# Kernel optimization log

Hardware: AMD Instinct MI355X
Metric: run time of the kernel (lower is better)

The kernel has to match this reference:

```python
import jax, jax.numpy as jnp
from jax import lax
import numpy as np

D_MODEL = 1024
BATCH = 4
SEQ = 8192
DEPTH = 4
DEC_BATCH = 32
DEC_SEQ = 16
PAST_LEN = 2048

CHUNK = 64
Q_BLOCK = 128
SB_BLOCK = 128
A_HEADS = 4
A_NOPE = 64
A_ROPE = 32
A_V = 128
A_KV_RANK = 256
ROPE_THETA = 10000.0
B_HEADS = 4
B_HEAD_DIM = 64
FORGET_BIAS_INIT = 2.0
C_HEADS = 4
C_HEAD_DIM = 64

A_WIDTH = A_HEADS * A_V
B_WIDTH = B_HEADS * B_HEAD_DIM
C_WIDTH = C_HEADS * C_HEAD_DIM
D_MIX = A_WIDTH + B_WIDTH + C_WIDTH
A_SCALE = (A_NOPE + A_ROPE) ** -0.5
B_SCALE = B_HEAD_DIM ** -0.5
C_SCALE = C_HEAD_DIM ** -0.5
IN_SIZES = (A_HEADS * A_NOPE, A_HEADS * A_ROPE, A_KV_RANK, A_ROPE,
            B_WIDTH, B_WIDTH, B_WIDTH, B_HEADS,
            C_WIDTH, C_WIDTH, C_WIDTH, D_MIX)
IN_COLS = int(sum(IN_SIZES))
IN_SPLITS = tuple(int(v) for v in np.cumsum(IN_SIZES)[:-1])
GROUP_SPLITS = (A_WIDTH, A_WIDTH + B_WIDTH)
NORM_EPS = 1e-6
NEG_INF = -1e30


def rmsnorm(x, g):
    xf = x.astype(jnp.float32)
    y = xf * lax.rsqrt(jnp.mean(xf * xf, axis=-1, keepdims=True) + NORM_EPS)
    return (y * g.astype(jnp.float32)).astype(x.dtype)


def rope(x, pos):
    half = x.shape[-1] // 2
    inv = ROPE_THETA ** (-jnp.arange(half, dtype=jnp.float32) / half)
    ang = pos.astype(jnp.float32)[:, None] * inv[None, :]
    ang = ang.reshape((ang.shape[0],) + (1,) * (x.ndim - 3) + (half,))
    cos, sin = jnp.cos(ang), jnp.sin(ang)
    xf = x.astype(jnp.float32)
    x1, x2 = xf[..., :half], xf[..., half:]
    return jnp.concatenate([x1 * cos - x2 * sin, x1 * sin + x2 * cos], axis=-1).astype(x.dtype)


def exclusive_suffix_sum(lk):
    L = lk.shape[-1]
    nk = -(-L // SB_BLOCK)
    pad = nk * SB_BLOCK - L
    lkp = jnp.pad(lk, ((0, 0), (0, 0), (0, 0), (0, pad))).reshape(lk.shape[:3] + (nk, SB_BLOCK))
    idx = jnp.arange(SB_BLOCK)
    tri = (idx[:, None] > idx[None, :]).astype(lk.dtype)
    within = jnp.einsum('bhqnj,js->bhqns', lkp, tri)
    bidx = jnp.arange(nk)
    btri = (bidx[:, None] > bidx[None, :]).astype(lk.dtype)
    later = jnp.einsum('bhqm,mn->bhqn', jnp.sum(lkp, axis=-1), btri)
    return (within + later[..., None]).reshape(lk.shape[:3] + (nk * SB_BLOCK,))[..., :L]


def project(h, pos, w_in, kv_norm, forget_bias):
    B, T, _ = h.shape
    (a_qn, a_qr, a_ckv, a_kr, b_q, b_k, b_v, b_f,
     c_q, c_k, c_v, gate) = jnp.split(h @ w_in, IN_SPLITS, axis=-1)
    a_qn = a_qn.reshape(B, T, A_HEADS, A_NOPE)
    a_qr = rope(a_qr.reshape(B, T, A_HEADS, A_ROPE), pos)
    a_ckv = rmsnorm(a_ckv, kv_norm)
    a_kr = rope(a_kr, pos)
    b_q = b_q.reshape(B, T, B_HEADS, B_HEAD_DIM)
    b_k = b_k.reshape(B, T, B_HEADS, B_HEAD_DIM)
    b_v = b_v.reshape(B, T, B_HEADS, B_HEAD_DIM)
    b_logf = jax.nn.log_sigmoid(b_f.astype(jnp.float32) + forget_bias.astype(jnp.float32))
    c_q = c_q.reshape(B, T, C_HEADS, C_HEAD_DIM)
    c_k = c_k.reshape(B, T, C_HEADS, C_HEAD_DIM)
    c_v = c_v.reshape(B, T, C_HEADS, C_HEAD_DIM)
    return (a_qn, a_qr, a_ckv, a_kr, b_q, b_k, b_v, b_logf, c_q, c_k, c_v, gate)


def attend_block(queries, keys, q_pos, k_pos):
    a_qn, a_qr, b_q, b_Fq, c_q = queries
    a_k, a_kr, a_v, b_k, b_v, b_Fk, c_k, c_v = keys
    B, Tq = a_qn.shape[0], a_qn.shape[1]
    s = (jnp.einsum('bqhd,bkhd->bhqk', a_qn, a_k)
         + jnp.einsum('bqhr,bkr->bhqk', a_qr, a_kr)).astype(jnp.float32)
    chunk_ok = (k_pos[None, :] // CHUNK) <= (q_pos[:, None] // CHUNK)
    p = jax.nn.softmax(jnp.where(chunk_ok, s, NEG_INF), axis=-1)
    o_a = jnp.einsum('bhqk,bkhd->bqhd', p.astype(a_v.dtype), a_v)
    causal = k_pos[None, :] <= q_pos[:, None]
    decay = jnp.transpose(b_Fq, (0, 2, 1))[:, :, :, None] - jnp.transpose(b_Fk, (0, 2, 1))[:, :, None, :]
    s = jnp.einsum('bqhd,bkhd->bhqk', b_q, b_k).astype(jnp.float32) + decay
    p = jax.nn.softmax(jnp.where(causal, s, NEG_INF), axis=-1)
    o_b = jnp.einsum('bhqk,bkhd->bqhd', p.astype(b_v.dtype), b_v)
    strict = k_pos[None, :] < q_pos[:, None]
    z = jnp.einsum('bqhd,bkhd->bhqk', c_q, c_k).astype(jnp.float32)
    log_keep = jnp.where(strict, jax.nn.log_sigmoid(-z), 0.0)
    log_after = exclusive_suffix_sum(log_keep)
    w = jnp.exp(jnp.where(strict, z + log_keep + log_after, NEG_INF))
    o_c = jnp.einsum('bhqk,bkhd->bqhd', w.astype(c_v.dtype), c_v)
    return jnp.concatenate([o_a.reshape(B, Tq, A_WIDTH), o_b.reshape(B, Tq, B_WIDTH),
                            o_c.reshape(B, Tq, C_WIDTH)], axis=-1)


def merge_groups(o, gate, out_norm, w_out):
    oa, ob, oc = jnp.split(o, GROUP_SPLITS, axis=-1)
    ga, gb, gc = jnp.split(out_norm, GROUP_SPLITS, axis=-1)
    normed = jnp.concatenate([rmsnorm(oa, ga), rmsnorm(ob, gb), rmsnorm(oc, gc)], axis=-1)
    return (normed * jax.nn.silu(gate)) @ w_out


def layer(x, pos, past, norm_pre, norm_post, w_in, kv_norm, w_uk, w_uv, forget_bias, out_norm, w_out):
    B, T, _ = x.shape
    h = rmsnorm(x, norm_pre)
    (a_qn, a_qr, a_ckv, a_kr, b_q, b_k, b_v, b_logf,
     c_q, c_k, c_v, gate) = project(h, pos, w_in, kv_norm, forget_bias)
    rows = (a_ckv, a_kr, b_k, b_v, b_logf, c_k, c_v)
    if past is None:
        full = rows
        k_pos = pos
    else:
        full = tuple(jnp.concatenate([pc.astype(r.dtype), r], axis=1) for pc, r in zip(past, rows))
        k_pos = jnp.arange(full[0].shape[1], dtype=jnp.int32)
    f_ckv, f_kr, f_bk, f_bv, f_logf, f_ck, f_cv = full
    a_k = jnp.einsum('bkr,rhd->bkhd', f_ckv, w_uk)
    a_v = jnp.einsum('bkr,rhd->bkhd', f_ckv, w_uv)
    F = lax.cumsum(f_logf.astype(jnp.float32), axis=1)
    Fq = F[:, F.shape[1] - T:]
    keys = (a_k, f_kr, a_v, f_bk, f_bv, F, f_ck, f_cv)
    queries = (a_qn * A_SCALE, a_qr * A_SCALE, b_q * B_SCALE, Fq, c_q * C_SCALE)
    if past is None:
        outs = []
        for i in range(T // Q_BLOCK):
            q0, q1 = i * Q_BLOCK, (i + 1) * Q_BLOCK
            outs.append(attend_block(tuple(t[:, q0:q1] for t in queries),
                                     tuple(t[:, :q1] for t in keys), pos[q0:q1], k_pos[:q1]))
        o = jnp.concatenate(outs, axis=1)
    else:
        o = attend_block(queries, keys, pos, k_pos)
    y = merge_groups(o, gate, out_norm, w_out)
    return x + rmsnorm(y, norm_post), rows


def setup_inputs(seed: int = 0) -> dict:
    key = jax.random.key(seed)
    ks = jax.random.split(key, 20)
    f32 = jnp.float32
    nrm = lambda k, shape, scale=1.0: scale * jax.random.normal(k, shape, f32)
    return {
        'x_prompt': nrm(ks[0], (BATCH, SEQ, D_MODEL)),
        'x_sample': nrm(ks[1], (DEC_BATCH, DEC_SEQ, D_MODEL)),
        'cache_mla_ckv': nrm(ks[2], (DEPTH, DEC_BATCH, PAST_LEN, A_KV_RANK)),
        'cache_mla_kpe': nrm(ks[3], (DEPTH, DEC_BATCH, PAST_LEN, A_ROPE)),
        'cache_fox_k': nrm(ks[4], (DEPTH, DEC_BATCH, PAST_LEN, B_HEADS, B_HEAD_DIM)),
        'cache_fox_v': nrm(ks[5], (DEPTH, DEC_BATCH, PAST_LEN, B_HEADS, B_HEAD_DIM)),
        'cache_fox_logf': jax.nn.log_sigmoid(FORGET_BIAS_INIT + nrm(ks[6], (DEPTH, DEC_BATCH, PAST_LEN, B_HEADS))),
        'cache_sb_k': nrm(ks[7], (DEPTH, DEC_BATCH, PAST_LEN, C_HEADS, C_HEAD_DIM)),
        'cache_sb_v': nrm(ks[8], (DEPTH, DEC_BATCH, PAST_LEN, C_HEADS, C_HEAD_DIM)),
        'norm_pre': 1.0 + nrm(ks[9], (DEPTH, D_MODEL), 0.05),
        'norm_post': 1.0 + nrm(ks[10], (DEPTH, D_MODEL), 0.05),
        'w_in': nrm(ks[11], (DEPTH, D_MODEL, IN_COLS), D_MODEL ** -0.5),
        'mla_kv_norm': 1.0 + nrm(ks[12], (DEPTH, A_KV_RANK), 0.05),
        'mla_w_uk': nrm(ks[13], (DEPTH, A_KV_RANK, A_HEADS, A_NOPE), A_KV_RANK ** -0.5),
        'mla_w_uv': nrm(ks[14], (DEPTH, A_KV_RANK, A_HEADS, A_V), A_KV_RANK ** -0.5),
        'fox_forget_bias': FORGET_BIAS_INIT + nrm(ks[15], (DEPTH, B_HEADS), 0.1),
        'out_norm': 1.0 + nrm(ks[16], (DEPTH, D_MIX), 0.05),
        'w_out': nrm(ks[17], (DEPTH, D_MIX, D_MODEL), D_MIX ** -0.5),
    }


def reference(x_prompt, x_sample, cache_mla_ckv, cache_mla_kpe, cache_fox_k, cache_fox_v,
              cache_fox_logf, cache_sb_k, cache_sb_v, norm_pre, norm_post, w_in, mla_kv_norm,
              mla_w_uk, mla_w_uv, fox_forget_bias, out_norm, w_out):
    past_len = cache_mla_ckv.shape[2]
    pos_p = jnp.arange(x_prompt.shape[1], dtype=jnp.int32)
    pos_s = past_len + jnp.arange(x_sample.shape[1], dtype=jnp.int32)
    xp, xs = x_prompt, x_sample
    rows_p, rows_s = [], []
    for l in range(DEPTH):
        wl = (norm_pre[l], norm_post[l], w_in[l], mla_kv_norm[l], mla_w_uk[l], mla_w_uv[l],
              fox_forget_bias[l], out_norm[l], w_out[l])
        xp, rp = layer(xp, pos_p, None, *wl)
        past = (cache_mla_ckv[l], cache_mla_kpe[l], cache_fox_k[l], cache_fox_v[l],
                cache_fox_logf[l], cache_sb_k[l], cache_sb_v[l])
        xs, rs = layer(xs, pos_s, past, *wl)
        rows_p.append(rp)
        rows_s.append(rs)
    st = lambda rows, i: jnp.stack([r[i] for r in rows], axis=0)
    return (xp, xs,
            st(rows_p, 0), st(rows_p, 1), st(rows_p, 2), st(rows_p, 3), st(rows_p, 4), st(rows_p, 5), st(rows_p, 6),
            st(rows_s, 0), st(rows_s, 1), st(rows_s, 2), st(rows_s, 3), st(rows_s, 4), st(rows_s, 5), st(rows_s, 6))
```

## Files before the change

kernel.hip:

```cpp
#include <hip/hip_runtime.h>
#include <cstdio>
#include <cstdint>
namespace pg8 {
#define PG8_LAS __attribute__((address_space(3)))
typedef unsigned short bf16_t;
typedef short bf16x8 __attribute__((ext_vector_type(8)));
typedef float f32x4 __attribute__((ext_vector_type(4)));
typedef unsigned u32x4 __attribute__((ext_vector_type(4)));
constexpr int BM = 256, BK = 64, HALF = 128, HTB = HALF * BK * 2  , STAGE_BYTES = 8 * HTB, NXCD = 8, WGM = 8;

__host__ __device__ __forceinline__ int lds_byte(int r, int c) { const int st = (r >> 4) * 2 + (c >> 5), rr = r & 15, cc = c & 31, ob = rr * 64 + cc * 2; return st * 1024 + (ob ^ (((ob >> 9) & 1) << 5)); }
__host__ __device__ __forceinline__ void stage_rc(int b, int& R, int& C) { const int st = b / 1024, sb = b % 1024, swz = sb ^ (((sb >> 9) & 1) << 5); R = (st >> 1) * 16 + swz / 64; C = (st & 1) * 32 + (swz % 64) / 2; }
__host__ __device__ __forceinline__ int perm32(int rho) { const int n = rho >> 4, i = rho & 15; return 8 * (i >> 2) + 4 * n + (i & 3); }

struct Unit { int pm, pn; };
struct Gemm { const bf16_t* A; const bf16_t* Bt; int M, N, K; };

struct StaticOrder {
    int nM, nN, nwg, G, c;
    __host__ __device__ void init(int M, int N, int G_, int c_) { nM = M / BM; nN = N / BM; nwg = nM * nN; G = G_; c = c_; }
    __host__ __device__ bool next(int i, Unit& u) const {
        const long L = (long)i * G + c; if (L >= nwg) return false;
        int wgid = (int)L; { const int q = nwg / NXCD, r = nwg % NXCD, xcd = wgid % NXCD, off = wgid / NXCD; wgid = (xcd < r ? xcd * (q + 1) : r * (q + 1) + (xcd - r) * q) + off; }
        const int nig = WGM * nN, gid = wgid / nig, fm = gid * WGM, gsz = (nM - fm) < WGM ? (nM - fm) : WGM;
// ... 792 lines not shown
        if (TYPE != 2) { const float lt = half_swap_sum(lrun); inv = 1.0f / lt; }
        float ssq = 0.f;
#pragma unroll
        for (int d = 0; d < NDB; ++d)
#pragma unroll
            for (int i = 0; i < 16; ++i) { o[d][i] *= inv; ssq += o[d][i] * o[d][i]; }
        ssq = half_swap_sum(ssq);
        const bool rowok = 32 * wid + r32 < nq;
        if (rowok) {
            if (hh == 0) WSP(float, WS_SS)[(size_t)qrow * 12 + TYPE * 4 + h] = ssq;
            const int col0 = (TYPE == 0 ? 0 : TYPE == 1 ? 512 : 768) + h * DV + 4 * hh;
#pragma unroll
            for (int d = 0; d < NDB; ++d) { u32x2 gw[4];
#pragma unroll
                for (int g = 0; g < 4; ++g) gw[g] = *(const u32x2*)(WSP(const bf16_t, WS_GATE) + (size_t)qrow * D + col0 + 32 * d + 8 * g);
#pragma unroll
                for (int g = 0; g < 4; ++g) { u32x2 w; w.x = cvtpk(o[d][4 * g] * bf_lo(gw[g].x), o[d][4 * g + 1] * bf_hi(gw[g].x)); w.y = cvtpk(o[d][4 * g + 2] * bf_lo(gw[g].y), o[d][4 * g + 3] * bf_hi(gw[g].y));
                    *(u32x2*)(WSP(bf16_t, WS_OP) + (size_t)qrow * D + col0 + 32 * d + 8 * g) = w; } }
        }
    }
#undef ATT_LOAD
#undef ATT_STORE
}

template <int TYPE>
__device__ __forceinline__ void attn_pp(unsigned char* ws, LAS unsigned char* lds, int l, int qrow0, int krow0, int qpos0, int h) {
    constexpr int DQK = TYPE == 0 ? 96 : 64, DV = TYPE == 0 ? 128 : 64, NS = DQK / 16, NDB = DV / 32;
    constexpr int KP = TYPE == 0 ? 208 : 144, VP = TYPE == 0 ? 320 : 192;
    constexpr int KBYTES = 64 * KP, VBYTES = 64 * VP, OFF_V = 3 * KBYTES, OFF_F = OFF_V + 3 * VBYTES, OFF_FLAG = OFF_F + 3 * 256;
    const int tid = fresh_tid(), lane = tid & 63, wid = __builtin_amdgcn_readfirstlane(tid >> 6), r32 = lane & 31, hh = lane >> 5;
    const bool lag = wid >= 4;
    const int qrow = qrow0 + 32 * wid + r32, qpos = qpos0 + 32 * wid + r32, qp_lo = qpos0 + 32 * wid, qp_hi = qp_lo + 31;
    const int jmax = (qpos0 + 255) >> 6;
    const int wjmax = TYPE == 0 ? (qp_lo >> 6) : TYPE == 1 ? (qp_hi >> 6) : ((qp_hi - 1) >> 6);
    constexpr bool ASC = (TYPE == 0);
#define PP_T(i) (ASC ? (i) : jmax - (i))
    const size_t Kg = TYPE == 0 ? WS_KA : TYPE == 1 ? WS_KB : WS_KC, Vg = TYPE == 0 ? WS_VA : TYPE == 1 ? WS_VB : WS_VC;
    constexpr int NKC = TYPE == 0 ? 2 : 1, NVC = TYPE == 0 ? 2 : 1;
    unsigned ksrc[NKC]; int kdst[NKC]; unsigned vsrc[NVC]; int vdst[NVC];
#pragma unroll
    for (int r = 0; r < NKC; ++r) {
        if (TYPE == 0) {
            if (r == 0) { const int row = tid >> 3, c = tid & 7; ksrc[r] = (unsigned)(WS_KA + ((size_t)(krow0 + row) * 256 + h * 64 + c * 8) * 2); kdst[r] = row * KP + c * 16; }
            else { const int row = (tid & 255) >> 2, c = tid & 3; ksrc[r] = (unsigned)(kr_off(l) + ((size_t)(krow0 + row) * 32 + c * 8) * 2); kdst[r] = row * KP + 128 + c * 16; } }
        else { const int row = tid >> 3, c = tid & 7; ksrc[r] = (unsigned)(Kg + ((size_t)(krow0 + row) * 256 + h * 64 + c * 8) * 2); kdst[r] = row * KP + c * 16; }
    }
#pragma unroll
    for (int r = 0; r < NVC; ++r) {
        if (TYPE == 0) { const int row = tid >> 4, c = tid & 15; vsrc[r] = (unsigned)(WS_VA + ((size_t)(krow0 + row) * 512 + h * 128 + c * 8) * 2); vdst[r] = row * VP + c * 16; }
        else { const int row = tid >> 3, c = tid & 7; vsrc[r] = (unsigned)(Vg + ((size_t)(krow0 + row) * 256 + h * 64 + c * 8) * 2); vdst[r] = row * VP + c * 16; }
    }
    constexpr unsigned kstepA = 64u * 256u * 2u, kstepR = 64u * 32u * 2u, vstep = 64u * (TYPE == 0 ? 512u : 256u) * 2u;
    u32x4 kreg[NKC], vreg[NVC]; float freg = 0.f;
#define PP_KLOAD(j) do { _Pragma("unroll") for (int r_ = 0; r_ < NKC; ++r_) kreg[r_] = *(const u32x4*)(ws + (ksrc[r_] + (unsigned)(j) * (r_ == 1 ? kstepR : kstepA))); \
        if (TYPE == 1) freg = WSP(const float, WS_FB)[(size_t)(krow0 + 64 * (j) + lane) * 4 + h]; } while (0)
#define PP_VLOAD(j) do { _Pragma("unroll") for (int r_ = 0; r_ < NVC; ++r_) vreg[r_] = *(const u32x4*)((ws + (size_t)r_ * 32 * 1024) + (vsrc[0] + (unsigned)(j) * vstep)); } while (0)
#define PP_KSTORE(sl) do { LAS unsigned char* kb_ = lds + (sl) * KBYTES; \
        _Pragma("unroll") for (int r_ = 0; r_ < NKC; ++r_) *(LAS u32x4*)(kb_ + kdst[r_]) = kreg[r_]; \
        if (TYPE == 1) ((LAS float*)(lds + OFF_F))[(sl) * 64 + lane] = freg; } while (0)
#define PP_VSTORE(sl) do { LAS unsigned char* vb_ = lds + OFF_V + (sl) * VBYTES; \
        _Pragma("unroll") for (int r_ = 0; r_ < NVC; ++r_) *(LAS u32x4*)(vb_ + vdst[0] + r_ * 32 * VP) = vreg[r_]; } while (0)
    bf16x8 qf[NS];
    { const bf16_t* qp = TYPE == 0 ? WSP(const bf16_t, WS_QA) + (size_t)qrow * 384 + h * 96 : (TYPE == 1 ? WSP(const bf16_t, WS_QB) : WSP(const bf16_t, WS_QC)) + (size_t)qrow * 256 + h * 64;
#pragma unroll
      for (int s = 0; s < NS; ++s) qf[s] = *(const bf16x8*)(qp + 16 * s + 8 * hh); }
    float fq = 0.f; if (TYPE == 1) fq = WSP(const float, WS_FB)[(size_t)(krow0 + qpos) * 4 + h];
    float bound = INFINITY;
    if (TYPE == 1) {
        float qn = 0.f;
#pragma unroll
        for (int s = 0; s < NS; ++s)
#pragma unroll
            for (int e = 0; e < 8; ++e) { const float x = __uint_as_float((unsigned)(unsigned short)qf[s][e] << 16); qn += x * x; }
        qn = half_swap_sum(qn);
        const unsigned* km = WSP(const unsigned, WS_CTL) + CW_KMAX + ((l * 4 + krow0 / PT) * 4 + h) * 2;
        bound = sqrtf(qn * (__uint_as_float(km[0]) + __uint_as_float(km[1]))) * 1.02f + 1.0f;
    }
    f32x16 o[NDB];
#pragma unroll
    for (int d = 0; d < NDB; ++d)
#pragma unroll
        for (int i = 0; i < 16; ++i) o[d][i] = 0.f;
    float mrun = 0.f, lrun = 0.f, carry = 0.f; bool wdone = false, pend = false, brk = false;
    float cin = (TYPE == 1) ? fq : 0.f;
    LAS unsigned* flags = (LAS unsigned*)(lds + OFF_FLAG);
    const int pir = (r32 & ~12) | ((r32 & 4) << 1) | ((r32 & 8) >> 1);
    const int krd = pir * KP + 16 * hh;
    const int vrd = (8 * hh + ((lane & 15) >> 2)) * VP + 32 * ((lane >> 4) & 1) + 8 * (lane & 3);
    f32x16 s0, s1; bf16x8 pk[4];
#pragma unroll
    for (int i = 0; i < 16; ++i) { s0[i] = cin; s1[i] = cin; }
#pragma unroll
    for (int i = 0; i < 4; ++i) pk[i] = (bf16x8){0, 0, 0, 0, 0, 0, 0, 0};
#define PP_KRD(sl) do { const LAS unsigned char* Kb_ = lds + (sl) * KBYTES; \
        _Pragma("unroll") for (int s = 0; s < NS; ++s) { kf0[s] = *(const LAS bf16x8*)(Kb_ + krd + 32 * s); kf1[s] = *(const LAS bf16x8*)(Kb_ + krd + 32 * KP + 32 * s); } } while (0)
#define PP_QKM() do { __builtin_amdgcn_sched_barrier(0); \
        _Pragma("unroll") for (int s = 0; s < NS; ++s) { s0 = MFMA32(kf0[s], qf[s], s0); s1 = MFMA32(kf1[s], qf[s], s1); } \
        __builtin_amdgcn_sched_barrier(0); } while (0)
#define PP_VRD(sl, d) do { const LAS unsigned char* Vb_ = lds + OFF_V + (sl) * VBYTES; \
        _Pragma("unroll") for (int ks = 0; ks < 4; ++ks) { vl[d][ks] = tr_rd(Vb_ + vrd + (16 * ks) * VP + 64 * (d)); vh[d][ks] = tr_rd(Vb_ + vrd + (16 * ks + 4) * VP + 64 * (d)); } } while (0)
#define PP_PVM(d) do { _Pragma("unroll") for (int ks = 0; ks < 4; ++ks) { const bf16x8 vf = __builtin_shufflevector(vl[d][ks], vh[d][ks], 0, 1, 2, 3, 4, 5, 6, 7); o[d] = MFMA32(vf, pk[ks], o[d]); } } while (0)
    PP_KLOAD(PP_T(0)); PP_VLOAD(PP_T(0)); PP_KSTORE(0); PP_VSTORE(0);
    PP_KLOAD(PP_T(1)); PP_KSTORE(1);
    PP_KLOAD(PP_T(2)); PP_VLOAD(PP_T(1));
    __syncthreads();
    if (PP_T(0) <= wjmax) { bf16x8 kf0[NS], kf1[NS]; PP_KRD(0); PP_QKM(); }
    if (lag) __syncthreads();
    int c = 0;
    for (int it = 0; it <= jmax; ++it) {
        const int j = PP_T(it), jn = PP_T(it + 1);
        const int c1 = c == 2 ? 0 : c + 1, c2 = c1 == 2 ? 0 : c1 + 1;
        bf16x8 kf0[NS], kf1[NS];
        s16x4 vl[NDB][4], vh[NDB][4];
        __syncthreads();
        if (TYPE != 0 && !lag && it > 0) { const u32x4 f0 = *(const LAS u32x4*)(flags + 8 * ((j + 1) & 1)), f1 = *(const LAS u32x4*)(flags + 8 * ((j + 1) & 1) + 4);
            const unsigned all = f0.x & f0.y & f0.z & f0.w & f1.x & f1.y & f1.z & f1.w; if (__builtin_amdgcn_readfirstlane(all)) { brk = true; break; } }
        PP_KSTORE(c2); PP_VSTORE(c1);
        const bool doq = it < jmax && jn <= wjmax && !wdone;
        PP_KRD(c1);
        { const int ik = it + 3 <= jmax ? it + 3 : jmax, iv = it + 2 <= jmax ? it + 2 : jmax; PP_KLOAD(PP_T(ik)); PP_VLOAD(PP_T(iv)); }
        if (j <= wjmax && !wdone) {
            const int kb0 = 64 * j + 8 * hh;
            const bool need_mask = TYPE == 0 ? false : TYPE == 1 ? (64 * j + 63 > qp_lo) : (64 * j + 63 >= qp_lo);
            if (TYPE != 2) {
                if (TYPE == 1) { const LAS float* F = (const LAS float*)(lds + OFF_F) + c * 64 + 8 * hh;
#pragma unroll
                    for (int a = 0; a < 2; ++a) { const f32x4 f0 = *(const LAS f32x4*)(F + 16 * a), f1 = *(const LAS f32x4*)(F + 16 * a + 4), g0 = *(const LAS f32x4*)(F + 32 + 16 * a), g1 = *(const LAS f32x4*)(F + 32 + 16 * a + 4);
#pragma unroll
                        for (int e = 0; e < 4; ++e) { s0[8 * a + e] -= f0[e]; s0[8 * a + 4 + e] -= f1[e]; s1[8 * a + e] -= g0[e]; s1[8 * a + 4 + e] -= g1[e]; } } }
                if (need_mask) {
#pragma unroll
                    for (int i = 0; i < 16; ++i) { const int k0 = kb0 + 16 * (i >> 3) + (i & 7), k1 = k0 + 32;
                        s0[i] = (k0 <= qpos) ? s0[i] : -INFINITY; s1[i] = (k1 <= qpos) ? s1[i] : -INFINITY; } }
#define MX3(a, b, c) __builtin_fmaxf(__builtin_fmaxf((a), (b)), (c))
                float rm;
                { const float t0 = MX3(s0[0], s0[1], s0[2]), t1 = MX3(s0[3], s0[4], s0[5]), t2 = MX3(s0[6], s0[7], s0[8]), t3 = MX3(s0[9], s0[10], s0[11]), t4 = MX3(s0[12], s0[13], s0[14]),
                              t5 = MX3(s1[0], s1[1], s1[2]), t6 = MX3(s1[3], s1[4], s1[5]), t7 = MX3(s1[6], s1[7], s1[8]), t8 = MX3(s1[9], s1[10], s1[11]), t9 = MX3(s1[12], s1[13], s1[14]);
                  const float u0 = MX3(t0, t1, t2), u1 = MX3(t3, t4, t5), u2 = MX3(t6, t7, t8), u3 = MX3(t9, s0[15], s1[15]); rm = __builtin_fmaxf(MX3(u0, u1, u2), u3); }
#undef MX3
                rm = half_swap_max(rm);
                const bool first = ASC ? (it == 0) : (j == wjmax);
                if (first || __any(rm > 8.0f)) {
                    const float dl = first ? rm : fmaxf(rm, 0.f);
                    mrun += dl;
#pragma unroll
                    for (int i = 0; i < 16; ++i) { s0[i] -= dl; s1[i] -= dl; }
                    cin = (TYPE == 1 ? fq : 0.f) - mrun;
                    if (!first) { const float f = __builtin_amdgcn_exp2f(-dl); lrun *= f;
#pragma unroll
                        for (int d = 0; d < NDB; ++d)
#pragma unroll
                            for (int i = 0; i < 16; ++i) o[d][i] *= f; }
                }
                f32x2_t ls2 = {0.f, 0.f};
#pragma unroll
                for (int i = 0; i < 16; ++i) { s0[i] = __builtin_amdgcn_exp2f(s0[i]); s1[i] = __builtin_amdgcn_exp2f(s1[i]); }
#pragma unroll
                for (int i = 0; i < 16; i += 2) { ls2 += (f32x2_t){s0[i], s0[i + 1]}; ls2 += (f32x2_t){s1[i], s1[i + 1]}; }
                lrun += ls2[0] + ls2[1];
                if (TYPE == 1 && j > 0) { const float fnext = ((const LAS float*)(lds + OFF_F))[c1 * 64 + 63]; wdone = __all(bound + (fq - fnext) - mrun < EXIT_LOG2); }
            } else {
                f32x16 lk0, lk1;
#pragma unroll
                for (int i = 0; i < 16; ++i) {
                    const float z0 = s0[i], z1 = s1[i];
                    const float sp0 = fmaxf(z0, 0.f) + __builtin_amdgcn_logf(1.0f + __builtin_amdgcn_exp2f(-fabsf(z0))), sp1 = fmaxf(z1, 0.f) + __builtin_amdgcn_logf(1.0f + __builtin_amdgcn_exp2f(-fabsf(z1)));
                    lk0[i] = -sp0; lk1[i] = -sp1; s0[i] = z0 - sp0; s1[i] = z1 - sp1; }
                if (need_mask) {
#pragma unroll
                    for (int i = 0; i < 16; ++i) { const int k0 = kb0 + 16 * (i >> 3) + (i & 7), k1 = k0 + 32; const bool ok0 = k0 < qpos, ok1 = k1 < qpos;
                        lk0[i] = ok0 ? lk0[i] : 0.f; lk1[i] = ok1 ? lk1[i] : 0.f; s0[i] = ok0 ? s0[i] : -INFINITY; s1[i] = ok1 ? s1[i] : -INFINITY; } }
                f32x16 sf0, sf1; float gt[4];
#pragma unroll
                for (int a = 0; a < 2; ++a) { float r0 = 0.f, r1 = 0.f;
#pragma unroll
                    for (int e = 7; e >= 0; --e) { sf0[8 * a + e] = r0; r0 += lk0[8 * a + e]; sf1[8 * a + e] = r1; r1 += lk1[8 * a + e]; }
                    gt[a] = r0; gt[2 + a] = r1; }
                float pt[4], gs[4];
#pragma unroll
                for (int cc = 0; cc < 4; ++cc) pt[cc] = __shfl_xor(gt[cc], 32);
                float later = 0.f;
#pragma unroll
                for (int cc = 3; cc >= 0; --cc) { gs[cc] = later + (hh == 0 ? pt[cc] : 0.f); later += gt[cc] + pt[cc]; }
#pragma unroll
                for (int i = 0; i < 16; ++i) { s0[i] = __builtin_amdgcn_exp2f(s0[i] + sf0[i] + gs[i >> 3] + carry); s1[i] = __builtin_amdgcn_exp2f(s1[i] + sf1[i] + gs[2 + (i >> 3)] + carry); }
                carry += later;
                wdone = __all(carry < EXIT_LOG2);
            }
            pk[0] = pack8(s0, 0); pk[1] = pack8(s0, 8); pk[2] = pack8(s1, 0); pk[3] = pack8(s1, 8); pend = true;
#pragma unroll
            for (int i = 0; i < 16; ++i) { s0[i] = cin; s1[i] = cin; }
        }
        if (TYPE != 0 && lane == 0) flags[8 * (j & 1) + wid] = wdone ? 1u : 0u;
        __syncthreads();
        bool allq = false;
        if (TYPE != 0 && lag) { const u32x4 f0 = *(const LAS u32x4*)(flags + 8 * (j & 1)), f1 = *(const LAS u32x4*)(flags + 8 * (j & 1) + 4);
            const unsigned all = f0.x & f0.y & f0.z & f0.w & f1.x & f1.y & f1.z & f1.w; allq = __builtin_amdgcn_readfirstlane(all) != 0u; }
        if (pend) PP_VRD(c, 0);
        if (doq && !wdone && !allq) PP_QKM();
        if (pend) {
            PP_VRD(c, 1); if (NDB > 2) { PP_VRD(c, 2); PP_VRD(c, 3); }
            __builtin_amdgcn_sched_barrier(0);
            PP_PVM(0); PP_PVM(1);
            if (NDB > 2) { PP_PVM(2); PP_PVM(3); }
            __builtin_amdgcn_sched_barrier(0);
            pend = false; }
        if (allq) { brk = true; break; }
        c = c1;
    }
    if (!lag && !brk) __syncthreads();
    __syncthreads();
#undef PP_T
#undef PP_KLOAD
#undef PP_VLOAD
#undef PP_KSTORE
#undef PP_VSTORE
#undef PP_KRD
#undef PP_QKM
#undef PP_VRD
#undef PP_PVM
    {
        float inv = 1.0f;
        if (TYPE != 2) { const float lt = half_swap_sum(lrun); inv = 1.0f / lt; }
        float ssq = 0.f;
#pragma unroll
        for (int d = 0; d < NDB; ++d)
#pragma unroll
            for (int i = 0; i < 16; ++i) { o[d][i] *= inv; ssq += o[d][i] * o[d][i]; }
        ssq = half_swap_sum(ssq);
        if (hh == 0) WSP(float, WS_SS)[(size_t)qrow * 12 + TYPE * 4 + h] = ssq;
        const int col0 = (TYPE == 0 ? 0 : TYPE == 1 ? 512 : 768) + h * DV + 4 * hh;
#pragma unroll
        for (int d = 0; d < NDB; ++d) { u32x2 gw[4];
#pragma unroll
            for (int g = 0; g < 4; ++g) gw[g] = *(const u32x2*)(WSP(const bf16_t, WS_GATE) + (size_t)qrow * D + col0 + 32 * d + 8 * g);
#pragma unroll
            for (int g = 0; g < 4; ++g) { u32x2 w; w.x = cvtpk(o[d][4 * g] * bf_lo(gw[g].x), o[d][4 * g + 1] * bf_hi(gw[g].x)); w.y = cvtpk(o[d][4 * g + 2] * bf_lo(gw[g].y), o[d][4 * g + 3] * bf_hi(gw[g].y));
                *(u32x2*)(WSP(bf16_t, WS_OP) + (size_t)qrow * D + col0 + 32 * d + 8 * g) = w; } }
    }
}

template <int TYPE>
__device__ __forceinline__ void sample_octet(unsigned char* ws, float* out, LAS unsigned char* lds, int l, int oct) {
    constexpr int DQK = TYPE == 0 ? 96 : 64, DV = TYPE == 0 ? 128 : 64, NS = DQK / 16, NDB = DV / 32, VP = TYPE == 0 ? 320 : 192;
    constexpr int NT = 65;
    const int tid = fresh_tid(), lane = tid & 63, wid = __builtin_amdgcn_readfirstlane(tid >> 6), r32 = lane & 31, hh = lane >> 5;
    const int unit = oct * 8 + wid, sb = unit >> 2, h = unit & 3;
    LAS unsigned char* Vl = lds + wid * 10240;
    const int krow0 = MP + sb * SPITCH, qrow = MP + sb * STN + min(r32, STN - 1), qpos = PAST + r32;
    bf16x8 qf[NS];
    { const bf16_t* qp = TYPE == 0 ? WSP(const bf16_t, WS_QA) + (size_t)qrow * 384 + h * 96 : (TYPE == 1 ? WSP(const bf16_t, WS_QB) : WSP(const bf16_t, WS_QC)) + (size_t)qrow * 256 + h * 64;
#pragma unroll
      for (int s = 0; s < NS; ++s) qf[s] = *(const bf16x8*)(qp + 16 * s + 8 * hh); }
    float fq = 0.f; if (TYPE == 1) fq = WSP(const float, WS_FB)[(size_t)(krow0 + min(qpos, SKEYS - 1)) * 4 + h];
    const int pir = (r32 & ~12) | ((r32 & 4) << 1) | ((r32 & 8) >> 1);
    const float* kc = nullptr; const float* vc = nullptr; const float* kn = nullptr; const float* vn = nullptr;
    if (TYPE != 0) { const size_t cb = ((size_t)l * SBN + sb) * PAST * 256 + h * 64, nb = ((size_t)l * MS + sb * STN) * 256 + h * 64;
        kc = inp(lds, TYPE == 1 ? 4 : 7) + cb; vc = inp(lds, TYPE == 1 ? 5 : 8) + cb; kn = out + (TYPE == 1 ? O_SFK : O_SSK) + nb; vn = out + (TYPE == 1 ? O_SFV : O_SSV) + nb; }
    const bf16_t* KAp = WSP(const bf16_t, WS_KA) + (size_t)krow0 * 256 + h * 64; const bf16_t* KRp = (const bf16_t*)(ws + kr_off(l)) + (size_t)krow0 * 32; const bf16_t* VAp = WSP(const bf16_t, WS_VA) + (size_t)krow0 * 512 + h * 128;
    constexpr int NKR = TYPE == 0 ? NS : 2 * NS, NVR = 8;
    constexpr int PD = 1;
    u32x4 kraw[PD][NKR], vraw[PD][NVR]; float fkr[2][2] = {{0.f, 0.f}, {0.f, 0.f}};
#define SO_LOAD(t, S) do { \
        if (TYPE == 0) { const size_t kr_ = (size_t)(32 * (t) + pir); \
            _Pragma("unroll") for (int s_ = 0; s_ < NS; ++s_) kraw[S][s_] = s_ < 4 ? *(const u32x4*)(KAp + kr_ * 256 + 16 * s_ + 8 * hh) : *(const u32x4*)(KRp + kr_ * 32 + 16 * (s_ - 4) + 8 * hh); \
            _Pragma("unroll") for (int i_ = 0; i_ < 8; ++i_) { const int m_ = lane + 64 * i_; vraw[S][i_] = *(const u32x4*)(VAp + (size_t)(32 * (t) + (m_ >> 4)) * 512 + (m_ & 15) * 8); } \
        } else { const float* kb_ = (t) < 64 ? kc + (size_t)(t) * 32 * 256 : kn; const float* vb_ = (t) < 64 ? vc + (size_t)(t) * 32 * 256 : vn; \
            const int rcap_ = (t) < 64 ? 31 : STN - 1;         \
            _Pragma("unroll") for (int s_ = 0; s_ < NS; ++s_) { const float* p_ = kb_ + (size_t)min(pir, rcap_) * 256 + 16 * s_ + 8 * hh; kraw[S][2 * s_] = *(const u32x4*)p_; kraw[S][2 * s_ + 1] = *(const u32x4*)(p_ + 4); } \
            _Pragma("unroll") for (int i_ = 0; i_ < 4; ++i_) { const int m_ = lane + 64 * i_; const float* p_ = vb_ + (size_t)min(m_ >> 3, rcap_) * 256 + (m_ & 7) * 8; vraw[S][2 * i_] = *(const u32x4*)p_; vraw[S][2 * i_ + 1] = *(const u32x4*)(p_ + 4); } \
            if (TYPE == 1) { fkr[S][0] = WSP(const float, WS_FB)[(size_t)(krow0 + 32 * (t) + 8 * hh + (lane & 7)) * 4 + h]; fkr[S][1] = WSP(const float, WS_FB)[(size_t)(krow0 + 32 * (t) + 16 + 8 * hh + (lane & 7)) * 4 + h]; } } } while (0)
#define F2B(a, b) (u32x4){cvtpk(__uint_as_float((a).x), __uint_as_float((a).y)), cvtpk(__uint_as_float((a).z), __uint_as_float((a).w)), cvtpk(__uint_as_float((b).x), __uint_as_float((b).y)), cvtpk(__uint_as_float((b).z), __uint_as_float((b).w))}
    f32x16 o[NDB];
#pragma unroll
    for (int d = 0; d < NDB; ++d)
#pragma unroll
        for (int i = 0; i < 16; ++i) o[d][i] = 0.f;
    float mrun = 0.f, lrun = 0.f, carry = 0.f; bool done = false;
    f32x16 negc;
#pragma unroll
    for (int i = 0; i < 16; ++i) negc[i] = (TYPE == 1) ? fq : 0.f;
    const int vrd = (8 * hh + ((lane & 15) >> 2)) * VP + 32 * ((lane >> 4) & 1) + 8 * (lane & 3);
#define SO_BODY(t, S) do { \
        bf16x8 kf[NS]; const float fk0 = fkr[S][0], fk1 = fkr[S][1]; \
        _Pragma("unroll") for (int s = 0; s < NS; ++s) kf[s] = TYPE == 0 ? __builtin_bit_cast(bf16x8, kraw[S][s]) : __builtin_bit_cast(bf16x8, F2B(kraw[S][2 * s], kraw[S][2 * s + 1])); \
        if (TYPE == 0) { _Pragma("unroll") for (int i = 0; i < 8; ++i) { const int m = lane + 64 * i; *(LAS u32x4*)(Vl + (m >> 4) * VP + (m & 15) * 16) = vraw[S][i]; } } \
        else { _Pragma("unroll") for (int i = 0; i < 4; ++i) { const int m = lane + 64 * i; *(LAS u32x4*)(Vl + (m >> 3) * VP + (m & 7) * 16) = F2B(vraw[S][2 * i], vraw[S][2 * i + 1]); } } \
        if ((t) >= PD) SO_LOAD((t) - PD, S); \
        f32x16 s0; \
         \
        _Pragma("unroll") for (int s = 0; s < NS; ++s) s0 = MFMA32(kf[s], qf[s], s == 0 ? negc : s0); \
         \
        const int kb0 = 32 * (t) + 8 * hh;                                          \
// ... 43 lines not shown
            _Pragma("unroll") for (int d = 0; d < NDB; ++d) _Pragma("unroll") for (int ks = 0; ks < 2; ++ks) { const bf16x8 vf = __builtin_shufflevector(vl[d][ks], vh[d][ks], 0, 1, 2, 3, 4, 5, 6, 7); o[d] = MFMA32(vf, pk[ks], o[d]); } \
             \
        } \
        if (TYPE == 2) done = __all(carry < EXIT_LOG2);        \
    } while (0)
    if (PD == 1) {
        SO_LOAD(NT - 1, 0);
        for (int t = NT - 1; t >= 0; --t) { SO_BODY(t, 0); if (TYPE == 2 && done) break; }
    } else {
        SO_LOAD(NT - 1, 0); SO_LOAD(NT - 2, PD - 1);
        for (int t = NT - 1; t >= 0; t -= 2) {
            SO_BODY(t, 0); if (done) break;
            if (t >= 1) { SO_BODY(t - 1, PD - 1); if (done) break; }
        }
    }
#undef SO_BODY
#undef SO_LOAD
#undef F2B
    {
        float inv = 1.0f;
        if (TYPE != 2) { const float lt = half_swap_sum(lrun); inv = 1.0f / lt; }
        float ssq = 0.f;
#pragma unroll
        for (int d = 0; d < NDB; ++d)
#pragma unroll
            for (int i = 0; i < 16; ++i) { o[d][i] *= inv; ssq += o[d][i] * o[d][i]; }
        ssq = half_swap_sum(ssq);
        if (r32 < STN) {
            if (hh == 0) WSP(float, WS_SS)[(size_t)qrow * 12 + TYPE * 4 + h] = ssq;
            const int col0 = (TYPE == 0 ? 0 : TYPE == 1 ? 512 : 768) + h * DV + 4 * hh;
#pragma unroll
            for (int d = 0; d < NDB; ++d) { u32x2 gw[4];
#pragma unroll
                for (int g = 0; g < 4; ++g) gw[g] = *(const u32x2*)(WSP(const bf16_t, WS_GATE) + (size_t)qrow * D + col0 + 32 * d + 8 * g);
#pragma unroll
                for (int g = 0; g < 4; ++g) { u32x2 w; w.x = cvtpk(o[d][4 * g] * bf_lo(gw[g].x), o[d][4 * g + 1] * bf_hi(gw[g].x)); w.y = cvtpk(o[d][4 * g + 2] * bf_lo(gw[g].y), o[d][4 * g + 3] * bf_hi(gw[g].y));
                    *(u32x2*)(WSP(bf16_t, WS_OP) + (size_t)qrow * D + col0 + 32 * d + 8 * g) = w; } }
        }
    }
    __syncthreads();
}
constexpr int CV_CHUNKS = 4096, N_CV_CKV = SBN * PAST * 256 / 8 / CV_CHUNKS, N_CV_KPE = SBN * PAST * 32 / 8 / CV_CHUNKS, N_CV = N_CV_CKV + N_CV_KPE;
constexpr int P0_I0 = 16 * (NINP / 32), P0_I1 = 4 * 24, P0_I2 = 16 * 32, P0_IL = P0_I0 + P0_I1 + P0_I2, N_WT = P0_IL / 8;
static_assert(P0_IL % 8 == 0, "weight items per layer in units of 8");
__device__ __forceinline__ void conv_unit(unsigned char* ws, LAS unsigned char* lds, int ln, int u) {
    const int tid = fresh_tid();
    const bool ckv = u < N_CV_CKV; const int v = ckv ? u : u - N_CV_CKV;
    const float* src = ckv ? inp(lds, 2) + (size_t)ln * SBN * PAST * 256 : inp(lds, 3) + (size_t)ln * SBN * PAST * 32;
    f32x4 a[8], b[8];
#pragma unroll
    for (int k = 0; k < 8; ++k) { const size_t q = (size_t)v * CV_CHUNKS + tid + 512 * k; a[k] = *(const f32x4*)(src + q * 8); b[k] = *(const f32x4*)(src + q * 8 + 4); }
#pragma unroll
    for (int k = 0; k < 8; ++k) { const int q = v * CV_CHUNKS + tid + 512 * k;
        bf16_t* dst; if (ckv) dst = WSP(bf16_t, WS_CKVB) + (size_t)M * 256 + (size_t)q * 8; else { const int per_b = PAST * 32 / 8, sb = q / per_b, rem = q % per_b; dst = (bf16_t*)(ws + kr_off(ln)) + (size_t)MP * 32 + (size_t)sb * SPITCH * 32 + (size_t)rem * 8; }
        u32x4 o; o.x = cvtpk(a[k][0], a[k][1]); o.y = cvtpk(a[k][2], a[k][3]); o.z = cvtpk(b[k][0], b[k][1]); o.w = cvtpk(b[k][2], b[k][3]); *(u32x4*)dst = o; }
}
__device__ __forceinline__ void weight_unit(unsigned char* ws, LAS unsigned char* lds, int ln, int u) {
    const int tid = fresh_tid(), lane = tid & 63, wid = __builtin_amdgcn_readfirstlane(tid >> 6);
    LAS float* scr = (LAS float*)(lds + wid * 16384);
    int r = u * 8 + wid;
    if (r < P0_I0) p0_item(ws, lds, 0, ln, r, scr, lane);
    else if (r < P0_I0 + P0_I1) p0_item(ws, lds, 1, ln, r - P0_I0, scr, lane);
    else p0_item(ws, lds, 2, ln, r - P0_I0 - P0_I1, scr, lane);
}
constexpr int NU_P = 32 * 16, NU_S = SBN * 4 / 8, NU_T = NU_P + NU_S, NU_ALL = 3 * NU_T;
__device__ __forceinline__ int q_fetch(unsigned* head, LAS int* slot) {
    __syncthreads();
    if (threadIdx.x == 0) *slot = (int)__hip_atomic_fetch_add(head, 1u, __ATOMIC_RELAXED, __HIP_MEMORY_SCOPE_AGENT);
    __syncthreads();
    return __builtin_amdgcn_readfirstlane(*slot);
}
template <int TYPE>
__device__ __forceinline__ void attn_prompt(unsigned char* ws, LAS unsigned char* lds, int l, int xq, int v) {
    const int qb = 31 - (v >> 1), bh = 2 * xq + (v & 1), b = bh >> 2, h = bh & 3;
#ifndef PP_MASK
#define PP_MASK 7
#endif
    if ((PP_MASK >> TYPE) & 1) attn_pp<TYPE>(ws, lds, l, b * PT + qb * 256, b * PT, qb * 256, h);
    else attn_unit<TYPE, false>(ws, lds, l, b * PT + qb * 256, 256, b * PT, qb * 256, PT, h);
}
template <int TYPE>
__device__ __forceinline__ void prompt_queues(unsigned char* ws, LAS unsigned char* lds, int l, LAS int* slot) {
    const int x = (int)(xb_xcc_id() & 7u);
#pragma nounroll
    for (int i = 0; i < 8; ++i) { const int xq = (x + i) & 7;
        unsigned* hq = (unsigned*)(ws + WS_CTL) + CW_XQ + ((l * 3 + TYPE) * 8 + xq) * 16;
        int v = q_fetch(hq, slot);
        while (v < 64) { attn_prompt<TYPE>(ws, lds, l, xq, v); v = q_fetch(hq, slot); }
    }
}
__device__ __forceinline__ void p4_attention(unsigned char* ws, float* out, int l, LAS unsigned char* lds, int rep) {
    unsigned* head = (unsigned*)(ws + WS_CTL) + CW_QUEUE + 64 * l + 16 * rep; LAS int* slot = (LAS int*)(lds + MISC_OFF + 64);
#define NEXT_BEGIN() int nx_ = 0; if (threadIdx.x == 0) nx_ = (int)__hip_atomic_fetch_add(head, 1u, __ATOMIC_RELAXED, __HIP_MEMORY_SCOPE_AGENT)
#define NEXT_END() do { if (threadIdx.x == 0) *slot = nx_; __syncthreads(); u = __builtin_amdgcn_readfirstlane(*slot); } while (0)
    const int ncv = (l + 1 < NL) ? N_CV : 0, nwt = (l + 1 < NL) ? N_WT : 0;
    const int b0 = ncv, b1 = b0 + nwt, b2 = b1 + NU_S, b3 = b2 + NU_S, b4 = b3 + NU_S;
    int u = q_fetch(head, slot);
    while (u < b0) { NEXT_BEGIN(); conv_unit(ws, lds, l + 1, u); NEXT_END(); }
    while (u < b1) { NEXT_BEGIN(); weight_unit(ws, lds, l + 1, u - b0); NEXT_END(); }
    while (u < b2) { NEXT_BEGIN(); sample_octet<0>(ws, out, lds, l, u - b1); NEXT_END(); }
    while (u < b3) { NEXT_BEGIN(); sample_octet<1>(ws, out, lds, l, u - b2); NEXT_END(); }
    while (u < b4) { NEXT_BEGIN(); sample_octet<2>(ws, out, lds, l, u - b3); NEXT_END(); }
    prompt_queues<0>(ws, lds, l, slot);
    prompt_queues<1>(ws, lds, l, slot);
    prompt_queues<2>(ws, lds, l, slot);
#undef NEXT_BEGIN
#undef NEXT_END
}
constexpr int N_PHASES = 2 + 5 * NL;
__global__ void __launch_bounds__(512, 2) fwd(Params P) {
    extern __shared__ __attribute__((aligned(16))) unsigned char lds_raw[];
    LAS unsigned char* lds = (LAS unsigned char*)lds_raw;
    const int tid = threadIdx.x;
    if (tid < 64) ((LAS unsigned*)(lds + MISC_OFF))[tid] = 0u;
    if (tid < 18) ((LAS unsigned long long*)(lds + PTR_OFF))[tid] = (unsigned long long)P.in[tid];
    __syncthreads();
    unsigned char* const ws0 = P.ws; float* const out0 = P.out;
    unsigned* ctl = (unsigned*)(ws0 + WS_CTL);
    XcdBarrier bar = xcd_barrier_post(ctl + CW_BAR, (volatile LAS unsigned*)(lds + MISC_OFF + 32));
    const int lo = P.ph_lo, hi = P.ph_hi;
#ifndef PHM
#define PHM 0x7f
#endif
#ifndef REP_P1
#define REP_P1 1
#endif
#ifndef REP_P2
#define REP_P2 1
#endif
#ifndef REP_P3
#define REP_P3 1
#endif
#ifndef REP_P4
#define REP_P4 1
#endif
#ifndef REP_P5
#define REP_P5 1
#endif
#define IN(k) (lo <= (k) && (k) < hi)
#define SEAM(k) do { if (IN(k) && IN((k) + 1)) { XcdBarrier b2_ = bar; unsigned* bb_ = b2_.bar; asm volatile("" : "+s"(bb_)); b2_.bar = bb_; xcd_barrier(b2_); } } while (0)
#define FRESH() unsigned long long ws_i_ = (unsigned long long)ws0, out_i_ = (unsigned long long)out0; asm volatile("" : "+s"(ws_i_), "+s"(out_i_)); unsigned char* ws = (unsigned char*)(GAS unsigned char*)ws_i_; float* out = (float*)(GAS float*)out_i_; (void)out
    if ((PHM & 1) && IN(0)) { FRESH(); p0_prologue(ws, lds); }
    SEAM(0);
    for (int l = 0; l <= NL; ++l) {
        const int pb = 1 + 5 * l;
        if ((PHM & 2) && IN(pb)) { FRESH(); p1_norm(ws, out, lds, l); }
        if (l == NL) break;
        SEAM(pb);
        if ((PHM & 4) && IN(pb + 1)) { FRESH();
            pg8::Gemm g{(const pg8::bf16_t*)(ws + WS_XN), (const pg8::bf16_t*)(ws + WS_WIN + (size_t)l * NINP * D * 2), M, NINP, D};
            pg8::StaticOrder S; S.init(M, NINP, (int)gridDim.x, (int)blockIdx.x);
            EpiP2 E; E.ws = ws; E.out = out; E.kvnorm = inp(lds, 12) + l * 256; E.fbias = inp(lds, 15) + l * 4; E.l = l; E.scr = (LAS float*)(lds + SCR_OFF);
            _Pragma("nounroll") for (int rep = 0; rep < REP_P2; ++rep) pg8::gemm_phase<EpiP2, pg8::StaticOrder, true, true>(lds, g, S, E);
        }
        SEAM(pb + 1);
        if ((PHM & 8) && IN(pb + 2)) { FRESH();
            if (blockIdx.x < 36) cumsum_task(ws, l, (int)blockIdx.x, lds);
            int k3 = 256; asm volatile("" : "+s"(k3));
            pg8::Gemm g{(const pg8::bf16_t*)(ws + WS_CKVB), (const pg8::bf16_t*)(ws + WS_WUKV + (size_t)l * 768 * 256 * 2), M3, 768, k3};
            pg8::StaticOrder S; S.init(M3, 768, (int)gridDim.x, (int)blockIdx.x);
            EpiP3 E; E.ws = ws;
            _Pragma("nounroll") for (int rep = 0; rep < REP_P3; ++rep) pg8::gemm_phase<EpiP3, pg8::StaticOrder, true, true>(lds, g, S, E);
        }
        SEAM(pb + 2);
        if ((PHM & 16) && IN(pb + 3)) { FRESH(); _Pragma("nounroll") for (int rep = 0; rep < REP_P4; ++rep) p4_attention(ws, out, l, lds, rep); }
        SEAM(pb + 3);
        if ((PHM & 64) && IN(pb + 4)) { FRESH();
            pg8::Gemm g{(const pg8::bf16_t*)(ws + WS_OP), (const pg8::bf16_t*)(ws + WS_WOUT + (size_t)l * D * D * 2), M, D, D};
            pg8::StaticOrder S; S.init(M, D, (int)gridDim.x, (int)blockIdx.x);
            EpiP5 E; E.ws = ws; E.tab = (LAS float*)(lds + SCR_OFF);
            _Pragma("nounroll") for (int rep = 0; rep < REP_P5; ++rep) pg8::gemm_phase<EpiP5, pg8::StaticOrder, true, true>(lds, g, S, E);
// ... 35 lines not shown
```

Measured before the change: 3.827 ms.

## Fold score bias into MFMA accumulator init, raise wave priority, smarter queue stealing

The attention score accumulators are now initialized through the first MFMA's C operand from a bias vector. This replaces the explicit reset of s0/s1 after each packing, which removes a per-tile vector move loop. Waves that run the lagging path get raised scheduling priority during the pipelined loop. The prompt work-queue loop now polls all eight per-XCD queue heads with atomic reads and jumps to the first one with work left, instead of walking the queues in order with a fetch-add on each. These changes trade a few extra atomics and a kept 16-register bias vector for less VALU work and less queue-drain overhead.

Result: no change. 3.791 ms (-1.0%).

```diff
diff --git a/kernel.hip b/kernel.hip
--- a/kernel.hip
+++ b/kernel.hip
@@ -898,20 +898,22 @@
 #pragma unroll
         for (int i = 0; i < 16; ++i) o[d][i] = 0.f;
     float mrun = 0.f, lrun = 0.f, carry = 0.f; bool wdone = false, pend = false, brk = false;
-    float cin = (TYPE == 1) ? fq : 0.f;
+    f32x16 negc;
+#pragma unroll
+    for (int i = 0; i < 16; ++i) negc[i] = (TYPE == 1) ? fq : 0.f;
     LAS unsigned* flags = (LAS unsigned*)(lds + OFF_FLAG);
     const int pir = (r32 & ~12) | ((r32 & 4) << 1) | ((r32 & 8) >> 1);
     const int krd = pir * KP + 16 * hh;
     const int vrd = (8 * hh + ((lane & 15) >> 2)) * VP + 32 * ((lane >> 4) & 1) + 8 * (lane & 3);
     f32x16 s0, s1; bf16x8 pk[4];
 #pragma unroll
-    for (int i = 0; i < 16; ++i) { s0[i] = cin; s1[i] = cin; }
+    for (int i = 0; i < 16; ++i) { s0[i] = 0.f; s1[i] = 0.f; }
 #pragma unroll
     for (int i = 0; i < 4; ++i) pk[i] = (bf16x8){0, 0, 0, 0, 0, 0, 0, 0};
 #define PP_KRD(sl) do { const LAS unsigned char* Kb_ = lds + (sl) * KBYTES; \
         _Pragma("unroll") for (int s = 0; s < NS; ++s) { kf0[s] = *(const LAS bf16x8*)(Kb_ + krd + 32 * s); kf1[s] = *(const LAS bf16x8*)(Kb_ + krd + 32 * KP + 32 * s); } } while (0)
 #define PP_QKM() do { __builtin_amdgcn_sched_barrier(0); \
-        _Pragma("unroll") for (int s = 0; s < NS; ++s) { s0 = MFMA32(kf0[s], qf[s], s0); s1 = MFMA32(kf1[s], qf[s], s1); } \
+        _Pragma("unroll") for (int s = 0; s < NS; ++s) { if (s == 0) { s0 = MFMA32(kf0[0], qf[0], negc); s1 = MFMA32(kf1[0], qf[0], negc); } else { s0 = MFMA32(kf0[s], qf[s], s0); s1 = MFMA32(kf1[s], qf[s], s1); } } \
         __builtin_amdgcn_sched_barrier(0); } while (0)
 #define PP_VRD(sl, d) do { const LAS unsigned char* Vb_ = lds + OFF_V + (sl) * VBYTES; \
         _Pragma("unroll") for (int ks = 0; ks < 4; ++ks) { vl[d][ks] = tr_rd(Vb_ + vrd + (16 * ks) * VP + 64 * (d)); vh[d][ks] = tr_rd(Vb_ + vrd + (16 * ks + 4) * VP + 64 * (d)); } } while (0)
@@ -921,7 +923,7 @@
     PP_KLOAD(PP_T(2)); PP_VLOAD(PP_T(1));
     __syncthreads();
     if (PP_T(0) <= wjmax) { bf16x8 kf0[NS], kf1[NS]; PP_KRD(0); PP_QKM(); }
-    if (lag) __syncthreads();
+    if (lag) { __builtin_amdgcn_s_setprio(1); __syncthreads(); }
     int c = 0;
     for (int it = 0; it <= jmax; ++it) {
         const int j = PP_T(it), jn = PP_T(it + 1);
@@ -961,7 +963,9 @@
                     mrun += dl;
 #pragma unroll
                     for (int i = 0; i < 16; ++i) { s0[i] -= dl; s1[i] -= dl; }
-                    cin = (TYPE == 1 ? fq : 0.f) - mrun;
+                    { const float cin = (TYPE == 1 ? fq : 0.f) - mrun;
+#pragma unroll
+                      for (int i = 0; i < 16; ++i) negc[i] = cin; }
                     if (!first) { const float f = __builtin_amdgcn_exp2f(-dl); lrun *= f;
 #pragma unroll
                         for (int d = 0; d < NDB; ++d)
@@ -1004,8 +1008,6 @@
                 wdone = __all(carry < EXIT_LOG2);
             }
             pk[0] = pack8(s0, 0); pk[1] = pack8(s0, 8); pk[2] = pack8(s1, 0); pk[3] = pack8(s1, 8); pend = true;
-#pragma unroll
-            for (int i = 0; i < 16; ++i) { s0[i] = cin; s1[i] = cin; }
         }
         if (TYPE != 0 && lane == 0) flags[8 * (j & 1) + wid] = wdone ? 1u : 0u;
         __syncthreads();
@@ -1025,6 +1027,7 @@
         c = c1;
     }
     if (!lag && !brk) __syncthreads();
+    __builtin_amdgcn_s_setprio(0);
     __syncthreads();
 #undef PP_T
 #undef PP_KLOAD
@@ -1234,11 +1237,22 @@
 template <int TYPE>
 __device__ __forceinline__ void prompt_queues(unsigned char* ws, LAS unsigned char* lds, int l, LAS int* slot) {
     const int x = (int)(xb_xcc_id() & 7u);
-#pragma nounroll
-    for (int i = 0; i < 8; ++i) { const int xq = (x + i) & 7;
-        unsigned* hq = (unsigned*)(ws + WS_CTL) + CW_XQ + ((l * 3 + TYPE) * 8 + xq) * 16;
-        int v = q_fetch(hq, slot);
-        while (v < 64) { attn_prompt<TYPE>(ws, lds, l, xq, v); v = q_fetch(hq, slot); }
+    unsigned* const hb = (unsigned*)(ws + WS_CTL) + CW_XQ + ((l * 3 + TYPE) * 8) * 16;
+    int xq = x;
+    int v = q_fetch(hb + xq * 16, slot);
+    for (;;) {
+        while (v < 64) { attn_prompt<TYPE>(ws, lds, l, xq, v); v = q_fetch(hb + xq * 16, slot); }
+        __syncthreads();
+        if (threadIdx.x == 0) { unsigned h[8];
+#pragma unroll
+            for (int i = 0; i < 8; ++i) h[i] = __hip_atomic_fetch_add(hb + ((x + i) & 7) * 16, 0u, __ATOMIC_RELAXED, __HIP_MEMORY_SCOPE_AGENT);
+            int pick = -1;
+#pragma unroll
+            for (int i = 7; i >= 0; --i) pick = h[i] < 64u ? ((x + i) & 7) : pick;
+            *slot = pick; }
+        __syncthreads(); xq = __builtin_amdgcn_readfirstlane(*slot);
+        if (xq < 0) break;
+        v = q_fetch(hb + xq * 16, slot);
     }
 }
 __device__ __forceinline__ void p4_attention(unsigned char* ws, float* out, int l, LAS unsigned char* lds, int rep) {
```
